# Kernel optimization log

Hardware: AMD Instinct MI355X
Metric: run time of the kernel (lower is better)

## Reference

```python
import math
import jax
import jax.numpy as jnp
from jax import lax

D_MODEL = 1024
BATCH = 32
SEQ = 256
DEPTH = 4
DEC_BATCH = 8
DEC_SEQ = 1024
PAST_LEN = 512

GRID_W = 64
EPS = 1e-6
N_EVEN = (DEPTH + 1) // 2
N_ODD = DEPTH // 2
SSD_HEADS = 16
SSD_HEAD_DIM = 64
D_SSD = SSD_HEADS * SSD_HEAD_DIM
SSD_GROUPS = 2
SSD_STATE = 64
SSD_CONV_W = 4
SSD_CHUNK = 128
SSD_CONV_CH = D_SSD + 2 * SSD_GROUPS * SSD_STATE
ATT_HEADS = 8
ATT_HALF_DIM = 64
ATT_V_DIM = 2 * ATT_HALF_DIM
D_ATT = ATT_HEADS * ATT_V_DIM
Q_BLOCK = 128
ROPE_THETA = 10000.0
AXIS_ROT_DIM = ATT_HALF_DIM // 2
D_RNN = 1024
RNN_BLOCKS = 16
RNN_BLOCK_W = D_RNN // RNN_BLOCKS
RNN_CONV_W = 4
RG_C = 8.0
D_FF = 2816
FFN_CONV_W = 3
D_IN_EVEN = D_SSD + SSD_CONV_CH + 2 * SSD_HEADS + 3 * D_ATT
D_IN_ODD = 2 * D_RNN


def rmsnorm(x, g):
    xf = x.astype(jnp.float32)
    y = xf * lax.rsqrt(jnp.mean(xf * xf, axis=-1, keepdims=True) + EPS)
    return (y * g.astype(jnp.float32)).astype(x.dtype)


def modulate(h, shift, scale):
    return h * (1.0 + scale) + shift


def ada_params(cvec, w_mod, b_mod):
    m = jax.nn.silu(cvec) @ w_mod + b_mod
    return jnp.split(m[:, None, :], 6, axis=-1)


def dwconv_centred(x, w, b):
    width = w.shape[0]
    left = width // 2
    right = width - 1 - left
    n = x.shape[1]
    xp = jnp.pad(x, ((0, 0), (left, right), (0, 0)))
    y = xp[:, 0:n] * w[0]
    for k in range(1, width):
        y = y + xp[:, k:k + n] * w[k]
    return y + b


def axial_rope_tables(n, dtype):
    rows = n // GRID_W
    row = jnp.repeat(jnp.arange(rows, dtype=jnp.float32), GRID_W)
    col = jnp.tile(jnp.arange(GRID_W, dtype=jnp.float32), rows)
    freqs = ROPE_THETA ** (-jnp.arange(0, AXIS_ROT_DIM, 2, dtype=jnp.float32) / AXIS_ROT_DIM)

    def tab(pos):
        ang = (pos[:, None] * freqs)[:, None, None, :]
        return jnp.cos(ang).astype(dtype), jnp.sin(ang).astype(dtype)

    cos_r, sin_r = tab(row)
    cos_c, sin_c = tab(col)
    return (cos_r, sin_r, cos_c, sin_c)


def rope_half(x, cos, sin):
    x1, x2 = jnp.split(x, 2, axis=-1)
    return jnp.concatenate([x1 * cos - x2 * sin, x1 * sin + x2 * cos], axis=-1)


def apply_axial_rope(x, tables):
    cos_r, sin_r, cos_c, sin_c = tables
    x_row, x_col = jnp.split(x, 2, axis=-1)
    return jnp.concatenate([rope_half(x_row, cos_r, sin_r), rope_half(x_col, cos_c, sin_c)], axis=-1)


def diff_attention(q, k, v, lam):
    b, nq, nh = q.shape[0], q.shape[1], q.shape[2]
    nb = nq // Q_BLOCK
    scale = ATT_HALF_DIM ** -0.5
    qb = jnp.moveaxis(q.reshape(b, nb, Q_BLOCK, nh, 2, ATT_HALF_DIM), 1, 0)

    def block(qi):
        s = jnp.einsum('bqhcd,bkhcd->bhcqk', qi, k, preferred_element_type=jnp.float32) * scale
        p = jax.nn.softmax(s, axis=-1)
        pd = (p[:, :, 0] - lam * p[:, :, 1]).astype(v.dtype)
        return jnp.einsum('bhqk,bkhe->bqhe', pd, v)

    o = lax.map(block, qb)
    return jnp.moveaxis(o, 0, 1).reshape(b, nq, nh, v.shape[-1])


def ssd_chunk_scan(x, dt, a, bm, cm, h0):
    f32 = jnp.float32
    b, n, nh, p = x.shape
    g, ns = bm.shape[2], bm.shape[3]
    hg = nh // g
    nc = n // SSD_CHUNK
    xc = x.reshape(b, nc, SSD_CHUNK, g, hg, p).astype(f32)
    dtc = dt.reshape(b, nc, SSD_CHUNK, g, hg)
    bc = bm.reshape(b, nc, SSD_CHUNK, g, ns).astype(f32)
    cc = cm.reshape(b, nc, SSD_CHUNK, g, ns).astype(f32)
    acs = jnp.cumsum(dtc * a.reshape(g, hg), axis=2)
    seg = acs[:, :, :, None] - acs[:, :, None, :]
    tril = jnp.tril(jnp.ones((SSD_CHUNK, SSD_CHUNK), dtype=bool))[:, :, None, None]
    lmat = jnp.exp(jnp.where(tril, seg, -jnp.inf))
    xdt = xc * dtc[..., None]
    cb = jnp.einsum('bcqgn,bckgn->bcqkg', cc, bc)
    y_diag = jnp.einsum('bcqkg,bcqkgh,bckghp->bcqghp', cb, lmat, xdt)
    decay_end = jnp.exp(acs[:, :, -1:] - acs)
    states = jnp.einsum('bckgn,bckgh,bckghp->bcghpn', bc, decay_end, xdt)
    chunk_decay = jnp.exp(acs[:, :, -1])

    def step(h, inp):
        dec, st = inp
        return dec[..., None, None] * h + st, h

    h_fin, prev = lax.scan(step, h0.reshape(b, g, hg, p, ns).astype(f32),
                           (jnp.moveaxis(chunk_decay, 1, 0), jnp.moveaxis(states, 1, 0)))
    prev = jnp.moveaxis(prev, 0, 1)
    y_off = jnp.einsum('bcqgn,bcghpn,bcqgh->bcqghp', cc, prev, jnp.exp(acs))
    y = (y_diag + y_off).reshape(b, n, nh, p).astype(x.dtype)
    return y, h_fin.reshape(b, nh, p, ns).astype(h0.dtype)


def ssd_bidirectional(xs, dt_raw, bm, cm, a_log, dt_bias, h0f, h0b):
    f32 = jnp.float32

    def flip(t):
        return jnp.flip(t, axis=1)

    a = -jnp.exp(a_log.astype(f32))
    dt_f = jax.nn.softplus(dt_raw[..., :SSD_HEADS].astype(f32) + dt_bias[0].astype(f32))
    dt_b = jax.nn.softplus(dt_raw[..., SSD_HEADS:].astype(f32) + dt_bias[1].astype(f32))
    y_f, h_f = ssd_chunk_scan(xs, dt_f, a[0], bm, cm, h0f)
    y_b, h_b = ssd_chunk_scan(flip(xs), flip(dt_b), a[1], flip(bm), flip(cm), h0b)
    return y_f + flip(y_b), h_f, h_b


def linear_scan(a, u, h0):
    u = u.at[:, 0].add(a[:, 0] * h0)

    def combine(lo, hi):
        return (lo[0] * hi[0], hi[0] * lo[1] + hi[1])

    _, h = lax.associative_scan(combine, (a, u), axis=1)
    return h, h[:, -1]


def rglru_direction(xr, wa, ba, wx, bx, lam, h0, reverse):
    f32 = jnp.float32
    b, n, _ = xr.shape
    xb = xr.reshape(b, n, RNN_BLOCKS, RNN_BLOCK_W)
    r = jax.nn.sigmoid(jnp.einsum('blnk,nkj->blnj', xb, wa).reshape(b, n, D_RNN) + ba)
    i = jax.nn.sigmoid(jnp.einsum('blnk,nkj->blnj', xb, wx).reshape(b, n, D_RNN) + bx)
    log_a = -RG_C * r.astype(f32) * jax.nn.softplus(-lam.astype(f32))
    a = jnp.exp(log_a)
    u = jnp.sqrt(-jnp.expm1(2.0 * log_a)) * (i * xr).astype(f32)
    if reverse:
        a, u = jnp.flip(a, axis=1), jnp.flip(u, axis=1)
    hseq, hlast = linear_scan(a, u, h0.astype(f32))
    if reverse:
        hseq = jnp.flip(hseq, axis=1)
    return hseq.astype(xr.dtype), hlast.astype(h0.dtype)


def even_mixer(h, w_in, conv_w, conv_b, a_log, dt_bias, d_skip, norm_g, lam_p, sub_g, w_out,
               lam_init, rope, ctx):
    b, n, _ = h.shape
    gn = SSD_GROUPS * SSD_STATE
    c1 = D_SSD
    c2 = c1 + SSD_CONV_CH
    c3 = c2 + 2 * SSD_HEADS
    c4 = c3 + D_ATT
    c5 = c4 + D_ATT
    z, xbc, dt_raw, q, k, v = jnp.split(h @ w_in, [c1, c2, c3, c4, c5], axis=-1)
    xbc = jax.nn.silu(dwconv_centred(xbc, conv_w, conv_b))
    xs, bm, cm = jnp.split(xbc, [D_SSD, D_SSD + gn], axis=-1)
    xs = xs.reshape(b, n, SSD_HEADS, SSD_HEAD_DIM)
    bm = bm.reshape(b, n, SSD_GROUPS, SSD_STATE)
    cm = cm.reshape(b, n, SSD_GROUPS, SSD_STATE)
    if ctx is None:
        h0f = jnp.zeros((b, SSD_HEADS, SSD_HEAD_DIM, SSD_STATE), h.dtype)
        h0b = h0f
    else:
        h0f, h0b = ctx[2], ctx[3]
    y, hf, hb = ssd_bidirectional(xs, dt_raw, bm, cm, a_log, dt_bias, h0f, h0b)
    y = y + d_skip[:, None] * xs
    y = rmsnorm(y.reshape(b, n, D_SSD) * jax.nn.silu(z), norm_g)
    q = q.reshape(b, n, ATT_HEADS, 2, ATT_HALF_DIM)
    k = k.reshape(b, n, ATT_HEADS, 2, ATT_HALF_DIM)
    v = v.reshape(b, n, ATT_HEADS, ATT_V_DIM)
    lp = lam_p.astype(jnp.float32)
    lam = jnp.exp(jnp.sum(lp[0] * lp[1])) - jnp.exp(jnp.sum(lp[2] * lp[3])) + lam_init
    if ctx is None:
        o = diff_attention(q, k, v, lam)
    else:
        q = apply_axial_rope(q, rope)
        k = apply_axial_rope(k, rope)
        o = diff_attention(q, jnp.concatenate([ctx[0], k], axis=1),
                           jnp.concatenate([ctx[1], v], axis=1), lam)
    o = rmsnorm(o, sub_g) * (1.0 - lam_init)
    out = jnp.concatenate([y, o.reshape(b, n, D_ATT)], axis=-1) @ w_out
    return out, (k, v, hf, hb)


def odd_mixer(h, w_in, conv_w, conv_b, wa, ba, wx, bx, lam, w_out, ctx):
    b = h.shape[0]
    gate, xr = jnp.split(h @ w_in, 2, axis=-1)
    xr = dwconv_centred(xr, conv_w, conv_b)
    if ctx is None:
        h0f = jnp.zeros((b, D_RNN), h.dtype)
        h0b = h0f
    else:
        h0f, h0b = ctx
    yf, hf = rglru_direction(xr, wa[0], ba[0], wx[0], bx[0], lam[0], h0f, False)
    yb, hb = rglru_direction(xr, wa[1], ba[1], wx[1], bx[1], lam[1], h0b, True)
    y = (yf + yb) * jax.nn.gelu(gate)
    return y @ w_out, (hf, hb)


def conv_ffn(h, w_up, conv_w, conv_b, w_down):
    u = dwconv_centred(h @ w_up, conv_w, conv_b)
    val, g = jnp.split(u, 2, axis=-1)
    return (jax.nn.silu(g) * val) @ w_down


def setup_inputs(seed: int = 0) -> dict:
    key = jax.random.key(seed)
    keys = iter(jax.random.split(key, 48))
    f32 = jnp.float32
    D = D_MODEL
    ne, no = N_EVEN, N_ODD

    def nrm(shape, scale):
        return jax.random.normal(next(keys), shape, f32) * scale

    def unif(shape, lo, hi):
        return jax.random.uniform(next(keys), shape, f32, lo, hi)

    dt0 = jnp.exp(unif((ne, 2, SSD_HEADS), math.log(1e-3), math.log(1e-1)))
    a_lru = unif((no, 2, D_RNN), 0.9, 0.999) ** (1.0 / RG_C)
    return {
# ... rest of the reference not shown
```

## Files before the change

### kernel.hip

```cpp
#include <hip/hip_runtime.h>
#include <hip/hip_cooperative_groups.h>
#include <cstdio>
#include <cstdint>
namespace cg = cooperative_groups;
#ifndef EN_G1
#define EN_G1 1
#endif
#ifndef EN_G2
#define EN_G2 1
#endif
#ifndef EN_G3
#define EN_G3 1
#endif
#ifndef REP_SSD
#define REP_SSD 1
#endif
#ifndef REP_ATTN
#define REP_ATTN 1
#endif
#ifndef REP_LRU
#define REP_LRU 1
#endif
#ifndef REP_ELT
#define REP_ELT 1
// ... 623 lines not shown
        }
        const float rstd = rsqrtf(wave_sum(ss, lane) * (1.f / D) + EPS);
        if (MODE == 0) {
            const int cond = m < NPROMPT ? 0 : 1 + ((m - NPROMPT) >> 10);
            const float* mp = mod_l + (size_t)cond * 6144 + shift_chunk * 1024;
#pragma unroll
            for (int jx = 0; jx < 4; ++jx) { const f32x4 sh = *(const f32x4*)(mp + 4 * lane + 256 * jx), sc = *(const f32x4*)(mp + 1024 + 4 * lane + 256 * jx);
                const f32x4 y = v[jx] * rstd * gv[jx]; const f32x4 hh = y * (sc + 1.f) + sh;
                u32x2 w; w.x = cvt_pk_bf16(hh.x, hh.y); w.y = cvt_pk_bf16(hh.z, hh.w);
                *(u32x2*)(hout + (size_t)m * D + 4 * lane + 256 * jx) = w; }
        } else {
#pragma unroll
            for (int jx = 0; jx < 4; ++jx) *(f32x4*)(X + (size_t)m * D + 4 * lane + 256 * jx) = v[jx] * rstd * gv[jx];
        }
    }
}

__device__ __forceinline__ void first_rows(const float* xp, const float* xs, float* X, const float* g, const float* mod0, bf16_t* XG, float* PART) {
    const int tid_ = opaque_tid(), lane = tid_ & 63, gw = blockIdx.x * 8 + (tid_ >> 6), NGW = gridDim.x * 8;
    f32x4 gv[4];
#pragma unroll
    for (int jx = 0; jx < 4; ++jx) gv[jx] = *(const f32x4*)(g + 4 * lane + 256 * jx);
    for (int m = gw; m < NTOK; m += NGW) {
        const float* src = m < NPROMPT ? xp + (size_t)m * D : xs + (size_t)(m - NPROMPT) * D;
        f32x4 v[4]; float ss = 0.f;
#pragma unroll
        for (int jx = 0; jx < 4; ++jx) { v[jx] = *(const f32x4*)(src + 4 * lane + 256 * jx); ss += (v[jx].x * v[jx].x + v[jx].y * v[jx].y) + (v[jx].z * v[jx].z + v[jx].w * v[jx].w); }
        ss = wave_sum(ss, lane);
        const int cond = m < NPROMPT ? 0 : 1 + ((m - NPROMPT) >> 10);
        const float* scp = mod0 + (size_t)cond * 6144 + 1024;
#pragma unroll
        for (int jx = 0; jx < 4; ++jx) { const f32x4 sc = *(const f32x4*)(scp + 4 * lane + 256 * jx); const f32x4 xg = v[jx] * gv[jx] * (sc + 1.f);
            u32x2 w; w.x = cvt_pk_bf16(xg.x, xg.y); w.y = cvt_pk_bf16(xg.z, xg.w); *(u32x2*)(XG + (size_t)m * D + 4 * lane + 256 * jx) = w; }
        if (lane < 4) *(f32x4*)(PART + (size_t)m * 16 + 4 * lane) = (f32x4){lane == 0 ? ss : 0.f, 0.f, 0.f, 0.f};
    }
}
__device__ __forceinline__ void sb_gemv_phase(const float* MODp, const bf16_t* WT, int nrows, int lmod, int chunk, float* out, int ostr) {
    const int tid_ = opaque_tid(), lane = tid_ & 63, gw = blockIdx.x * 8 + (tid_ >> 6), NGW = gridDim.x * 8;
    float sh[9][16];
#pragma unroll
    for (int ci = 0; ci < 9; ++ci) { const float* sp = MODp + ((size_t)lmod * 9 + ci) * 6144 + chunk * 1024 + 16 * lane;
#pragma unroll
        for (int q4 = 0; q4 < 4; ++q4) { const f32x4 t = *(const f32x4*)(sp + 4 * q4); sh[ci][4 * q4] = t.x; sh[ci][4 * q4 + 1] = t.y; sh[ci][4 * q4 + 2] = t.z; sh[ci][4 * q4 + 3] = t.w; } }
    for (int n = gw; n < nrows; n += NGW) {
        float w[16]; unpack8(*(const u32x4*)(WT + (size_t)n * 1024 + 16 * lane), w); unpack8(*(const u32x4*)(WT + (size_t)n * 1024 + 16 * lane + 8), w + 8);
        float r[9];
#pragma unroll
        for (int ci = 0; ci < 9; ++ci) { float a = 0.f;
#pragma unroll
            for (int e = 0; e < 16; ++e) a += sh[ci][e] * w[e];
            r[ci] = wave_sum(a, lane); }
        if (lane == 0) {
#pragma unroll
            for (int ci = 0; ci < 9; ++ci) out[(size_t)ci * ostr + n] = r[ci]; }
    }
}

__device__ __forceinline__ void ffn_act_phase(const bf16_t* U, const float* cw, const float* cb, bf16_t* A2) {
    const int gtid = blockIdx.x * 512 + opaque_tid(), nthreads = gridDim.x * 512;
    constexpr int NCG = NFF / 8, RUN = 16, NRUN = NTOK / RUN;
    for (int it = gtid; it < NCG * NRUN; it += nthreads) {
        const int cg8 = it % NCG, run = it / NCG, t0 = run * RUN, col = cg8 * 8;
        const int Lm = t0 < NPROMPT ? 255 : 1023;
        const bool first = (t0 & Lm) == 0, last = ((t0 + RUN) & Lm) == 0;
        float wv[3][8], wg[3][8], bv[8], bg[8];
#pragma unroll
        for (int k = 0; k < 3; ++k) {
#pragma unroll
            for (int e = 0; e < 8; ++e) { wv[k][e] = cw[k * NFF2 + col + e]; wg[k][e] = cw[k * NFF2 + NFF + col + e]; } }
#pragma unroll
        for (int e = 0; e < 8; ++e) { bv[e] = cb[col + e]; bg[e] = cb[NFF + col + e]; }
        float pv[8], pg[8], cv[8], cgv[8], nv[8], ng[8];
        const bf16_t* base = U + (size_t)t0 * NFF2 + 256 * (col >> 7) + (col & 127);
        if (first) {
#pragma unroll
            for (int e = 0; e < 8; ++e) { pv[e] = 0.f; pg[e] = 0.f; } }
        else { unpack8(*(const u32x4*)(base - NFF2), pv); unpack8(*(const u32x4*)(base - NFF2 + 128), pg); }
        unpack8(*(const u32x4*)base, cv); unpack8(*(const u32x4*)(base + 128), cgv);
        for (int i = 0; i < RUN; ++i) {
            if (i == RUN - 1 && last) {
#pragma unroll
                for (int e = 0; e < 8; ++e) { nv[e] = 0.f; ng[e] = 0.f; } }
            else { const bf16_t* nb = base + (size_t)(i + 1) * NFF2; unpack8(*(const u32x4*)nb, nv); unpack8(*(const u32x4*)(nb + 128), ng); }
            float o[8];
#pragma unroll
            for (int e = 0; e < 8; ++e) { const float val = bv[e] + wv[0][e] * pv[e] + wv[1][e] * cv[e] + wv[2][e] * nv[e];
                const float gg = bg[e] + wg[0][e] * pg[e] + wg[1][e] * cgv[e] + wg[2][e] * ng[e]; o[e] = siluf_(gg) * val; }
            *(u32x4*)(A2 + (size_t)(t0 + i) * NFF + col) = pack8(o);
#pragma unroll
            for (int e = 0; e < 8; ++e) { pv[e] = cv[e]; pg[e] = cgv[e]; cv[e] = nv[e]; cgv[e] = ng[e]; }
        }
    }
}

__device__ __forceinline__ void ssd_gate_phase(const bf16_t* YF, const bf16_t* YB, const bf16_t* P1, const float* ng, bf16_t* A2) {
    const int tid_ = opaque_tid(), lane = tid_ & 63, gw = blockIdx.x * 8 + (tid_ >> 6), NGW = gridDim.x * 8;
    for (int m = gw; m < NTOK; m += NGW) {
        float v[2][8]; float ss = 0.f;
#pragma unroll
        for (int jx = 0; jx < 2; ++jx) { const int c = 8 * lane + 512 * jx; float a[8], b[8], z[8];
            unpack8(*(const u32x4*)(YF + (size_t)m * D + c), a); unpack8(*(const u32x4*)(YB + (size_t)m * D + c), b); unpack8(*(const u32x4*)(P1 + (size_t)m * NIN_E + c), z);
#pragma unroll
            for (int e = 0; e < 8; ++e) { const float y = (a[e] + b[e]) * siluf_(z[e]); v[jx][e] = y; ss += y * y; } }
        const float rstd = rsqrtf(wave_sum(ss, lane) * (1.f / D) + EPS);
#pragma unroll
        for (int jx = 0; jx < 2; ++jx) { const int c = 8 * lane + 512 * jx; float o[8];
#pragma unroll
            for (int e = 0; e < 8; ++e) o[e] = v[jx][e] * rstd * ng[c + e];
            *(u32x4*)(A2 + (size_t)m * 2048 + c) = pack8(o); }
    }
}
__device__ __forceinline__ void lru_gate_phase(const bf16_t* YF, const bf16_t* YB, const bf16_t* P1, bf16_t* A2) {
    const int gtid = blockIdx.x * 512 + opaque_tid(), nthreads = gridDim.x * 512;
    for (int it = gtid; it < NTOK * 128; it += nthreads) {
        const int m = it >> 7, c = (it & 127) * 8; float a[8], b[8], gt[8], o[8];
        unpack8(*(const u32x4*)(YF + (size_t)m * D + c), a); unpack8(*(const u32x4*)(YB + (size_t)m * D + c), b); unpack8(*(const u32x4*)(P1 + (size_t)m * 2048 + c), gt);
#pragma unroll
        for (int e = 0; e < 8; ++e) o[e] = (a[e] + b[e]) * gelu_tanh(gt[e]);
        *(u32x4*)(A2 + (size_t)m * D + c) = pack8(o);
    }
}


__device__ __forceinline__ void cache_to_bf16(const float* ck, const float* cv, int j, bf16_t* KC) {
    const int gtid = blockIdx.x * 512 + opaque_tid(), nthreads = gridDim.x * 512;
    for (int it = gtid; it < 2 * 524288; it += nthreads) {
        const int which = it >= 524288, r = it & 524287, b = r >> 16, e8 = r & 65535;
        const float* src = (which ? cv : ck) + ((size_t)(b * 2 + j) * 524288 + (size_t)e8 * 8);
        const f32x4 a = *(const f32x4*)src, c = *(const f32x4*)(src + 4);
        u32x4 w; w.x = cvt_pk_bf16(a.x, a.y); w.y = cvt_pk_bf16(a.z, a.w); w.z = cvt_pk_bf16(c.x, c.y); w.w = cvt_pk_bf16(c.z, c.w);
        *(u32x4*)(KC + (size_t)which * 4194304 + (size_t)b * 524288 + (size_t)e8 * 8) = w;
    }
}

__device__ __forceinline__ void ssd_unit(LAS unsigned char* lds, const bf16_t* P1, const float* DT, int seqrow0, int Lseq, int bidx, bool sample, int h, int j,
                                         const float* conv_w, const float* conv_b, const float* a_log, const float* dt_bias, const float* ssd_d,
                                         const float* st_f, const float* st_b, float* out_f, float* out_b, bf16_t* YF, bf16_t* YB) {
    const int tid = opaque_tid(), wave = __builtin_amdgcn_readfirstlane(tid >> 6), dir = wave >> 2, wq = wave & 3, tg = tid & 255;
    int lane = tid & 63, l15 = lane & 15, lq = lane >> 4;
    LAS unsigned char* base = lds + dir * 65536;
    LAS unsigned char* Cs = base, *Bs = base + 9216, *BTw = base + 18432, *XTs = base + 27648, *Ms = base + 36864;
    const int g = h >> 3;
    const float Aneg = -__expf(a_log[j * 32 + dir * 16 + h]); const float dtb = dt_bias[j * 32 + dir * 16 + h]; const float Dh = ssd_d[j * 16 + h];
    f32x4 Hacc[4];
    {
        const float* st = (dir == 0 ? st_f : st_b) + ((size_t)(bidx * 2 + j) * 16 + h) * 4096;
#pragma unroll
        for (int ni = 0; ni < 4; ++ni)
#pragma unroll
            for (int jj = 0; jj < 4; ++jj) Hacc[ni][jj] = sample ? st[(16 * wq + lq * 4 + jj) * 64 + 16 * ni + l15] : 0.f;
    }
    bf16_t* Y = dir == 0 ? YF : YB;
    const int nch = Lseq >> 6;
    const int a = wq;
    const int cgp = a == 0 ? (lane >> 3) : (lane & 7), run = a == 0 ? (lane & 7) : (lane >> 3);
    const int chan = (a == 0 ? h * 64 : (a == 1 ? 1024 + g * 64 : 1152 + g * 64)) + cgp * 8;
    float dtraw = 0.f;
    u32x4 raw[11];
#define SSD_LOADRAW(ci) do { if (wq < 3) { const int c_ = dir == 0 ? (ci) : nch - 1 - (ci); const int tl0_ = 64 * c_ + 8 * run; \
        _Pragma("unroll") for (int r = 0; r < 11; ++r) { const int tt = tl0_ - 2 + r; \
            raw[r] = (tt >= 0 && tt < Lseq) ? *(const u32x4*)(P1 + (size_t)(seqrow0 + tt) * NIN_E + COL_XBC + chan) : (u32x4){0u, 0u, 0u, 0u}; } } } while (0)
#define SSD_ISSUE(ci) do { const int c_ = dir == 0 ? (ci) : nch - 1 - (ci); const int tb_ = seqrow0 + 64 * c_; \
        if (wq == 0) dtraw = DT[(size_t)(tb_ + lane) * 32 + dir * 16 + h]; } while (0)
#define SSD_PREP(buf) do { LAS unsigned char* Hs_ = base + 46080 + 9216 * (buf); \
        _Pragma("unroll") for (int ni = 0; ni < 4; ++ni) _Pragma("unroll") for (int jj = 0; jj < 4; ++jj) \
            *(LAS unsigned short*)(Hs_ + ((16 * wq + lq * 4 + jj) * 72 + 16 * ni + l15) * 2) = f2bf(Hacc[ni][jj]); \
        if (wq == 0) { const float dtv = softplusf_(dtraw + dtb); const float da = dtv * Aneg; float ps = da; \
            _Pragma("unroll") for (int o = 1; o < 64; o <<= 1) { const float t = shfl_idx_l(ps, lane >= o ? lane - o : lane); if (lane >= o) ps += t; } \
            const float total = shfl_idx_l(ps, 63); \
            ((LAS float*)(base + 64512 + 512 * (buf)))[lane] = dtv; ((LAS float*)(base + 64768 + 512 * (buf)))[lane] = dir == 0 ? ps : (total - ps + da); } } while (0)
    LDS_BARRIER();
    SSD_ISSUE(0);
    SSD_PREP(0);
    SSD_LOADRAW(0);
    for (int i = 0; i < nch; ++i) {
        asm volatile("" : "+v"(lane), "+v"(l15), "+v"(lq));
        const int c = dir == 0 ? i : nch - 1 - i; const int tb = seqrow0 + 64 * c; const int buf = i & 1;
        LAS unsigned char* Hs = base + 46080 + 9216 * buf; LAS float* dts = (LAS float*)(base + 64512 + 512 * buf); LAS float* acss = (LAS float*)(base + 64768 + 512 * buf);
        LDS_BARRIER();
        const float acs_last = acss[dir == 0 ? 63 : 0];
        if (wq < 3) {
            float wv[4][8], bv[8];
            { int chan_ = chan; asm volatile("" : "+v"(chan_));
#pragma unroll
              for (int jj = 0; jj < 4; ++jj) { const float* wp = conv_w + (size_t)(j * 4 + jj) * 1280 + chan_; const f32x4 w0 = *(const f32x4*)wp, w1 = *(const f32x4*)(wp + 4);
                wv[jj][0] = w0.x; wv[jj][1] = w0.y; wv[jj][2] = w0.z; wv[jj][3] = w0.w; wv[jj][4] = w1.x; wv[jj][5] = w1.y; wv[jj][6] = w1.z; wv[jj][7] = w1.w; }
              const f32x4 b0 = *(const f32x4*)(conv_b + j * 1280 + chan_), b1 = *(const f32x4*)(conv_b + j * 1280 + chan_ + 4);
              bv[0] = b0.x; bv[1] = b0.y; bv[2] = b0.z; bv[3] = b0.w; bv[4] = b1.x; bv[5] = b1.y; bv[6] = b1.z; bv[7] = b1.w; }
            unsigned pk[8][4];
            float r0[8], r1[8], r2[8], vp[8];
            unpack8(raw[0], r0); unpack8(raw[1], r1); unpack8(raw[2], r2);
#pragma unroll
            for (int tk = 0; tk < 8; ++tk) {
                float r3[8], v[8];
                unpack8(raw[tk + 3], r3);
#pragma unroll
                for (int e = 0; e < 8; ++e) { const float xx = bv[e] + wv[0][e] * r0[e] + wv[1][e] * r1[e] + wv[2][e] * r2[e] + wv[3][e] * r3[e]; v[e] = xx * __builtin_amdgcn_rcpf(1.f + __expf(-xx)); }
                const int k = 8 * run + tk;
                if (a == 1) { *(LAS u32x4*)(Bs + (k * 72 + cgp * 8) * 2) = pack8(v); const float wk = __expf(acs_last - acss[k]) * dts[k];
#pragma unroll
                    for (int e = 0; e < 8; ++e) v[e] *= wk; }
                else if (a == 2) *(LAS u32x4*)(Cs + (k * 72 + cgp * 8) * 2) = pack8(v);
                if (tk & 1) {
#pragma unroll
                    for (int e = 0; e < 8; ++e) pk[e][tk >> 1] = cvt_pk_bf16(vp[e], v[e]);
                } else {
#pragma unroll
                    for (int e = 0; e < 8; ++e) vp[e] = v[e];
                }
#pragma unroll
                for (int e = 0; e < 8; ++e) { r0[e] = r1[e]; r1[e] = r2[e]; r2[e] = r3[e]; }
                asm volatile("" ::: "memory");
            }
            const int k0r = 8 * run, tpos0 = (k0r & 32) | ((k0r & 8) << 1) | ((k0r & 16) >> 2);
            if (a < 2) { LAS unsigned char* dstT = a == 0 ? XTs : BTw;
#pragma unroll
                for (int e = 0; e < 8; ++e) { *(LAS u32x2*)(dstT + ((cgp * 8 + e) * 72 + tpos0) * 2) = (u32x2){pk[e][0], pk[e][1]}; *(LAS u32x2*)(dstT + ((cgp * 8 + e) * 72 + tpos0 + 8) * 2) = (u32x2){pk[e][2], pk[e][3]}; } }
        }
        if (i + 1 < nch) { SSD_ISSUE(i + 1); SSD_LOADRAW(i + 1); }
        LDS_BARRIER();
        const int q = 16 * wq + l15; const float acs_q = acss[q];
        unsigned mp[4][2];
        {
            bf16x8 cf[2];
#pragma unroll
            for (int kk = 0; kk < 2; ++kk) cf[kk] = lds_frag(Cs + (q * 72 + 32 * kk + lq * 8) * 2);
#pragma unroll
            for (int ni = 0; ni < 4; ++ni) { f32x4 gt = {0.f, 0.f, 0.f, 0.f};
#pragma unroll
                for (int kk = 0; kk < 2; ++kk) gt = MFMA16(lds_frag(Bs + ((16 * ni + l15) * 72 + 32 * kk + lq * 8) * 2), cf[kk], gt);
                float mv[4];
#pragma unroll
                for (int jj = 0; jj < 4; ++jj) { const int k = 16 * ni + 4 * lq + jj; const bool ok = dir == 0 ? (k <= q) : (k >= q);
                    mv[jj] = ok ? gt[jj] * __expf(acs_q - acss[k]) * dts[k] : 0.f; }
                mp[ni][0] = cvt_pk_bf16(mv[0], mv[1]); mp[ni][1] = cvt_pk_bf16(mv[2], mv[3]); }
        }
        {
            bf16x8 mf[2], cf[2];
#pragma unroll
            for (int kk = 0; kk < 2; ++kk) { mf[kk] = __builtin_bit_cast(bf16x8, (u32x4){mp[2 * kk][0], mp[2 * kk][1], mp[2 * kk + 1][0], mp[2 * kk + 1][1]}); cf[kk] = lds_frag(Cs + (q * 72 + 32 * kk + lq * 8) * 2); }
            const float eq = __expf(acs_q); const int qpos = (q & 32) | ((q & 12) << 1) | ((q & 16) >> 2) | (q & 3);
#pragma unroll
            for (int ni = 0; ni < 4; ++ni) { f32x4 yd = {0.f, 0.f, 0.f, 0.f}, yo = yd;
#pragma unroll
                for (int kk = 0; kk < 2; ++kk) { yd = MFMA16(lds_frag(XTs + ((16 * ni + l15) * 72 + 32 * kk + lq * 8) * 2), mf[kk], yd);
                                                 yo = MFMA16(lds_frag(Hs + ((16 * ni + l15) * 72 + 32 * kk + lq * 8) * 2), cf[kk], yo); }
                float yv[4];
#pragma unroll
                for (int jj = 0; jj < 4; ++jj) { yv[jj] = yd[jj] + eq * yo[jj];
                    if (dir == 0) yv[jj] += Dh * bf2f(*(const LAS unsigned short*)(XTs + ((16 * ni + 4 * lq + jj) * 72 + qpos) * 2)); }
                u32x2 w; w.x = cvt_pk_bf16(yv[0], yv[1]); w.y = cvt_pk_bf16(yv[2], yv[3]);
                *(u32x2*)(Y + (size_t)(tb + q) * D + h * 64 + 16 * ni + 4 * lq) = w; }
        }
        {
            const float decay = __expf(acs_last);
            bf16x8 xf[2];
#pragma unroll
            for (int kk = 0; kk < 2; ++kk) xf[kk] = lds_frag(XTs + ((16 * wq + l15) * 72 + 32 * kk + lq * 8) * 2);
#pragma unroll
            for (int ni = 0; ni < 4; ++ni) { Hacc[ni] = Hacc[ni] * decay;
#pragma unroll
                for (int kk = 0; kk < 2; ++kk) Hacc[ni] = MFMA16(xf[kk], lds_frag(BTw + ((16 * ni + l15) * 72 + 32 * kk + lq * 8) * 2), Hacc[ni]); }
        }
        if (i + 1 < nch) SSD_PREP(buf ^ 1);
    }
#undef SSD_LOADRAW
#undef SSD_ISSUE
#undef SSD_PREP
    if (!sample) {
        float* o = (dir == 0 ? out_f : out_b) + ((size_t)(bidx * 2 + j) * 16 + h) * 4096;
#pragma unroll
        for (int ni = 0; ni < 4; ++ni)
#pragma unroll
            for (int jj = 0; jj < 4; ++jj) o[(16 * wq + lq * 4 + jj) * 64 + 16 * ni + l15] = Hacc[ni][jj];
    }
}

__device__ __forceinline__ void lru_unit(LAS unsigned char* lds, const bf16_t* P1, int seqrow0, int Lseq, int bidx, bool sample, int kb, int jo, const bf16_t* LRUW,
                                         const float* conv_w, const float* conv_b, const float* ba, const float* bx, const float* lam,
                                         const float* st_f, const float* st_b, float* out_f, float* out_b, bf16_t* YF, bf16_t* YB) {
    const int tid = opaque_tid(), wave = __builtin_amdgcn_readfirstlane(tid >> 6), lane = tid & 63, dir = wave >> 2, wq = wave & 3, tg = tid & 255, l15 = lane & 15, lq = lane >> 4;
    LAS unsigned char* base = lds + dir * 65536;
    LAS unsigned char* XC = base, *WA = base + 9216, *WX = base + 18432;
    LAS float* As = (LAS float*)(base + 27648); LAS float* Us = (LAS float*)(base + 44288);
    LDS_BARRIER();
#pragma unroll
    for (int which = 0; which < 2; ++which) {
        const bf16_t* src = LRUW + ((size_t)((jo * 2 + dir) * 2 + which) * 16 + kb) * 4096;
        LAS unsigned char* dst = which == 0 ? WA : WX;
#pragma unroll
        for (int it = 0; it < 2; ++it) { const int idx = it * 256 + tg, r = idx >> 3, cc = idx & 7;
            *(LAS u32x4*)(dst + (r * 72 + cc * 8) * 2) = *(const u32x4*)(src + r * 64 + cc * 8); }
    }
    float bav[4], bxv[4], spl[4];
#pragma unroll
    for (int ni = 0; ni < 4; ++ni) { const int ch = kb * 64 + 16 * ni + l15; bav[ni] = ba[(jo * 2 + dir) * 1024 + ch]; bxv[ni] = bx[(jo * 2 + dir) * 1024 + ch]; spl[ni] = -8.f * softplusf_(-lam[(jo * 2 + dir) * 1024 + ch]); }
    float hst = 0.f;
    if (sample && tg < 64) hst = (dir == 0 ? st_f : st_b)[(size_t)(bidx * 2 + jo) * 1024 + kb * 64 + tg];
    bf16_t* Y = dir == 0 ? YF : YB;
    const int ntile = Lseq >> 6;
    u32x4 rawl[2][4];
#define LRU_ISSUE(ti) do { const int c_ = dir == 0 ? (ti) : ntile - 1 - (ti); const int tb_ = seqrow0 + 64 * c_; \
        _Pragma("unroll") for (int it = 0; it < 2; ++it) { const int idx = it * 256 + tg, k = idx >> 3, cgp = idx & 7; const int tl = tb_ + k - seqrow0; \
            _Pragma("unroll") for (int jj = 0; jj < 4; ++jj) { const int tt = tl - 2 + jj; \
                rawl[it][jj] = (tt >= 0 && tt < Lseq) ? *(const u32x4*)(P1 + (size_t)(seqrow0 + tt) * 2048 + 1024 + kb * 64 + cgp * 8) : (u32x4){0u, 0u, 0u, 0u}; } } } while (0)
    LRU_ISSUE(0);
    for (int i = 0; i < ntile; ++i) {
        const int c = dir == 0 ? i : ntile - 1 - i; const int tb = seqrow0 + 64 * c;
        LDS_BARRIER();
#pragma unroll
        for (int it = 0; it < 2; ++it) {
            const int idx = it * 256 + tg, k = idx >> 3, cgp = idx & 7; const int chan = kb * 64 + cgp * 8;
            float av[8];
            { const f32x4 b0 = *(const f32x4*)(conv_b + jo * 1024 + chan), b1 = *(const f32x4*)(conv_b + jo * 1024 + chan + 4);
              av[0] = b0.x; av[1] = b0.y; av[2] = b0.z; av[3] = b0.w; av[4] = b1.x; av[5] = b1.y; av[6] = b1.z; av[7] = b1.w; }
#pragma unroll
            for (int jj = 0; jj < 4; ++jj) { float r[8]; unpack8(rawl[it][jj], r);
                    const float* wp = conv_w + (size_t)(jo * 4 + jj) * 1024 + chan; const f32x4 w0 = *(const f32x4*)wp, w1 = *(const f32x4*)(wp + 4);
                    av[0] += w0.x * r[0]; av[1] += w0.y * r[1]; av[2] += w0.z * r[2]; av[3] += w0.w * r[3]; av[4] += w1.x * r[4]; av[5] += w1.y * r[5]; av[6] += w1.z * r[6]; av[7] += w1.w * r[7]; }
            *(LAS u32x4*)(XC + (k * 72 + cgp * 8) * 2) = pack8(av);
        }
        if (i + 1 < ntile) LRU_ISSUE(i + 1);
        LDS_BARRIER();
        {
            bf16x8 xf[2];
#pragma unroll
            for (int kk = 0; kk < 2; ++kk) xf[kk] = lds_frag(XC + ((16 * wq + l15) * 72 + 32 * kk + lq * 8) * 2);
#pragma unroll
            for (int ni = 0; ni < 4; ++ni) { f32x4 ra = {0.f, 0.f, 0.f, 0.f}, ri = ra;
#pragma unroll
                for (int kk = 0; kk < 2; ++kk) { ra = MFMA16(xf[kk], lds_frag(WA + ((16 * ni + l15) * 72 + 32 * kk + lq * 8) * 2), ra);
                                                 ri = MFMA16(xf[kk], lds_frag(WX + ((16 * ni + l15) * 72 + 32 * kk + lq * 8) * 2), ri); }
#pragma unroll
                for (int jj = 0; jj < 4; ++jj) { const int tok = 16 * wq + 4 * lq + jj, ch = 16 * ni + l15;
                    const float r = __builtin_amdgcn_rcpf(1.f + __expf(-(ra[jj] + bav[ni]))), ig = __builtin_amdgcn_rcpf(1.f + __expf(-(ri[jj] + bxv[ni])));
                    const float log_a = spl[ni] * r; const float a = __expf(log_a);
                    const float xc = bf2f(*(const LAS unsigned short*)(XC + (tok * 72 + ch) * 2));
                    const float uu = __builtin_amdgcn_sqrtf(fmaxf(1.f - a * a, 0.f)) * (ig * xc);
                    As[tok * 65 + ch] = a; Us[tok * 65 + ch] = uu; }
            }
        }
        LDS_BARRIER();
        if (tg < 64) {
#pragma unroll 8
            for (int s = 0; s < 64; ++s) { const int tok = dir == 0 ? s : 63 - s;
                hst = As[tok * 65 + tg] * hst + Us[tok * 65 + tg];
                Us[tok * 65 + tg] = hst; }
        }
        LDS_BARRIER();
#pragma unroll
        for (int it = 0; it < 2; ++it) { const int idx = it * 256 + tg, tok = idx >> 3, c8 = idx & 7; float o[8];
#pragma unroll
            for (int e = 0; e < 8; ++e) o[e] = Us[tok * 65 + c8 * 8 + e];
            *(u32x4*)(Y + (size_t)(tb + tok) * D + kb * 64 + c8 * 8) = pack8(o); }
    }
#undef LRU_ISSUE
    if (!sample && tg < 64) (dir == 0 ? out_f : out_b)[(size_t)(bidx * 2 + jo) * 1024 + kb * 64 + tg] = hst;
}

__device__ __forceinline__ void attn_unit(LAS unsigned char* lds, const bf16_t* P1, const bf16_t* cacheK, const bf16_t* cacheV, int seqrow0, int nkc, int nkn, int qrow, int h,
                                          const float* lp, float lam_init, const float* sub_g, bf16_t* A2) {
    const int tid = opaque_tid(), wave = __builtin_amdgcn_readfirstlane(tid >> 6), lane = tid & 63, comp = wave >> 2, wq = wave & 3, l15 = lane & 15, lq = lane >> 4;
    LAS unsigned char* Ks = lds; LAS unsigned char* VT = lds + 17408; LAS unsigned char* Pw = lds + 35840 + wave * 4608; LAS float* O1 = (LAS float*)(lds + 73728);
    bf16x8 qf[2][2];
    {
        const bf16_t* qb = P1 + (size_t)(qrow + 32 * wq) * NIN_E + COL_Q + h * 128 + comp * 64;
#pragma unroll
        for (int mi = 0; mi < 2; ++mi)
#pragma unroll
            for (int kk = 0; kk < 2; ++kk) qf[mi][kk] = *(const bf16x8*)(qb + (size_t)(16 * mi + l15) * NIN_E + 32 * kk + lq * 8);
    }
    float m_run[2] = {-1e30f, -1e30f}, l_run[2] = {0.f, 0.f};
    f32x4 oT[2][8];
#pragma unroll
    for (int mi = 0; mi < 2; ++mi)
#pragma unroll
        for (int ei = 0; ei < 8; ++ei) oT[mi][ei] = (f32x4){0.f, 0.f, 0.f, 0.f};
    const int ntile = (nkc + nkn) >> 6;
    const int sk = tid >> 3, sc0 = (tid & 7) * 16;
    const int vkey = tid & 63, vc0 = (tid >> 6) * 16, vpos = (vkey & 32) | ((vkey & 12) << 1) | ((vkey & 16) >> 2) | (vkey & 3);
    u32x4 pk0, pk1, pv0, pv1;
#define ATT_PREFETCH(T) do { const int key0_ = (T) * 64; \
        const bf16_t* kp_ = key0_ < nkc ? cacheK + (size_t)(key0_ + sk) * 1024 + h * 128 + sc0 : P1 + (size_t)(seqrow0 + key0_ - nkc + sk) * NIN_E + COL_K + h * 128 + sc0; \
        const bf16_t* vp_ = key0_ < nkc ? cacheV + (size_t)(key0_ + vkey) * 1024 + h * 128 + vc0 : P1 + (size_t)(seqrow0 + key0_ - nkc + vkey) * NIN_E + COL_V + h * 128 + vc0; \
        pk0 = *(const u32x4*)kp_; pk1 = *(const u32x4*)(kp_ + 8); pv0 = *(const u32x4*)vp_; pv1 = *(const u32x4*)(vp_ + 8); } while (0)
    ATT_PREFETCH(0);
    for (int tile = 0; tile < ntile; ++tile) {
        LDS_BARRIER();
        {
            *(LAS u32x4*)(Ks + (sk * 136 + sc0) * 2) = pk0; *(LAS u32x4*)(Ks + (sk * 136 + sc0 + 8) * 2) = pk1;
            const unsigned vw[8] = {pv0.x, pv0.y, pv0.z, pv0.w, pv1.x, pv1.y, pv1.z, pv1.w};
#pragma unroll
            for (int e = 0; e < 8; ++e) { *(LAS unsigned short*)(VT + ((vc0 + 2 * e) * 72 + vpos) * 2) = (unsigned short)(vw[e] & 0xffffu); *(LAS unsigned short*)(VT + ((vc0 + 2 * e + 1) * 72 + vpos) * 2) = (unsigned short)(vw[e] >> 16); }
        }
        LDS_BARRIER();
        if (tile + 1 < ntile) ATT_PREFETCH(tile + 1);
        f32x4 st[2][4];
#pragma unroll
        for (int ni = 0; ni < 4; ++ni) {
            bf16x8 kf[2];
#pragma unroll
            for (int kk = 0; kk < 2; ++kk) kf[kk] = lds_frag(Ks + ((16 * ni + l15) * 136 + comp * 64 + 32 * kk + lq * 8) * 2);
#pragma unroll
            for (int mi = 0; mi < 2; ++mi) { f32x4 s = {0.f, 0.f, 0.f, 0.f};
#pragma unroll
                for (int kk = 0; kk < 2; ++kk) s = MFMA16(kf[kk], qf[mi][kk], s);
                st[mi][ni] = s; }
        }
        float mnew[2]; bool changed = false;
#pragma unroll
        for (int mi = 0; mi < 2; ++mi) {
            float mx = -1e30f;
#pragma unroll
            for (int ni = 0; ni < 4; ++ni)
#pragma unroll
                for (int jj = 0; jj < 4; ++jj) mx = fmaxf(mx, st[mi][ni][jj]);
            mx = x16_max(mx); mx = x32_max(mx);
            mnew[mi] = mx > m_run[mi] + 8.f ? mx : m_run[mi];
            changed = changed || (mnew[mi] != m_run[mi]);
        }
        if (__builtin_amdgcn_ballot_w64(changed) != 0ull) {
#pragma unroll
            for (int mi = 0; mi < 2; ++mi) { const float alpha = __builtin_amdgcn_exp2f(m_run[mi] - mnew[mi]); m_run[mi] = mnew[mi]; l_run[mi] *= alpha;
#pragma unroll
                for (int ei = 0; ei < 8; ++ei) oT[mi][ei] = oT[mi][ei] * alpha; }
        }
        unsigned pp[2][4][2];
#pragma unroll
        for (int mi = 0; mi < 2; ++mi) {
            float ls = 0.f;
#pragma unroll
            for (int ni = 0; ni < 4; ++ni) { float pv[4];
#pragma unroll
                for (int jj = 0; jj < 4; ++jj) { pv[jj] = __builtin_amdgcn_exp2f(st[mi][ni][jj] - m_run[mi]); ls += pv[jj]; }
                pp[mi][ni][0] = cvt_pk_bf16(pv[0], pv[1]); pp[mi][ni][1] = cvt_pk_bf16(pv[2], pv[3]); }
            l_run[mi] += ls;
        }
#pragma unroll
        for (int kk = 0; kk < 2; ++kk) {
            bf16x8 pa[2];
#pragma unroll
            for (int mi = 0; mi < 2; ++mi) pa[mi] = __builtin_bit_cast(bf16x8, (u32x4){pp[mi][2 * kk][0], pp[mi][2 * kk][1], pp[mi][2 * kk + 1][0], pp[mi][2 * kk + 1][1]});
#pragma unroll
            for (int ei = 0; ei < 8; ++ei) { const bf16x8 vb = lds_frag(VT + ((16 * ei + l15) * 72 + 32 * kk + lq * 8) * 2);
#pragma unroll
                for (int mi = 0; mi < 2; ++mi) oT[mi][ei] = MFMA16(vb, pa[mi], oT[mi][ei]); }
        }
        CBAR();
    }
#pragma unroll
    for (int mi = 0; mi < 2; ++mi) { float l = l_run[mi]; l = x16_sum(l); l = x32_sum(l); const float inv = 1.f / l;
#pragma unroll
        for (int ei = 0; ei < 8; ++ei) oT[mi][ei] = oT[mi][ei] * inv; }
#undef ATT_PREFETCH
    const float lam = __expf(wave_sum(lp[lane] * lp[64 + lane], lane)) - __expf(wave_sum(lp[128 + lane] * lp[192 + lane], lane)) + lam_init;
    const float oscale = 1.f - lam_init;
    if (comp == 1) {
#pragma unroll
        for (int mi = 0; mi < 2; ++mi)
#pragma unroll
            for (int ei = 0; ei < 8; ++ei) *(LAS f32x4*)(O1 + (32 * wq + 16 * mi + l15) * 132 + 16 * ei + 4 * lq) = oT[mi][ei];
    }
    __syncthreads();
    if (comp == 0) {
#pragma unroll
        for (int mi = 0; mi < 2; ++mi) { float ss = 0.f;
#pragma unroll
            for (int ei = 0; ei < 8; ++ei) { const f32x4 o1 = *(const LAS f32x4*)(O1 + (32 * wq + 16 * mi + l15) * 132 + 16 * ei + 4 * lq); const f32x4 o = oT[mi][ei] - o1 * lam; oT[mi][ei] = o;
                ss += (o.x * o.x + o.y * o.y) + (o.z * o.z + o.w * o.w); }
            ss = x16_sum(ss); ss = x32_sum(ss);
            const float rstd = rsqrtf(ss * (1.f / 128.f) + EPS) * oscale;
// ... 263 lines not shown
```

Baseline: 3.480 ms.

## Split SSD conv prep across all eight waves and hoist LRU conv weights

The SSD chunk loop's causal conv + SiLU preprocessing, previously done by 3 of 4 waves per direction on 8-token runs with an 11-row register prefetch, is now spread over 12 half-run work items across all 8 waves, including cross-direction work by waves 4-7. Each item handles 4 tokens with a 7-row load issued inside the loop. The prefetch of the next chunk's raw rows is dropped. In the LRU kernel the conv weights and bias are loaded once into registers before the tile loop instead of on every tile. This trades load/compute overlap for better wave balance and less register pressure.

```diff
diff --git a/kernel.hip b/kernel.hip
--- a/kernel.hip
+++ b/kernel.hip
@@ -799,14 +799,7 @@
     }
     bf16_t* Y = dir == 0 ? YF : YB;
     const int nch = Lseq >> 6;
-    const int a = wq;
-    const int cgp = a == 0 ? (lane >> 3) : (lane & 7), run = a == 0 ? (lane & 7) : (lane >> 3);
-    const int chan = (a == 0 ? h * 64 : (a == 1 ? 1024 + g * 64 : 1152 + g * 64)) + cgp * 8;
     float dtraw = 0.f;
-    u32x4 raw[11];
-#define SSD_LOADRAW(ci) do { if (wq < 3) { const int c_ = dir == 0 ? (ci) : nch - 1 - (ci); const int tl0_ = 64 * c_ + 8 * run; \
-        _Pragma("unroll") for (int r = 0; r < 11; ++r) { const int tt = tl0_ - 2 + r; \
-            raw[r] = (tt >= 0 && tt < Lseq) ? *(const u32x4*)(P1 + (size_t)(seqrow0 + tt) * NIN_E + COL_XBC + chan) : (u32x4){0u, 0u, 0u, 0u}; } } } while (0)
 #define SSD_ISSUE(ci) do { const int c_ = dir == 0 ? (ci) : nch - 1 - (ci); const int tb_ = seqrow0 + 64 * c_; \
         if (wq == 0) dtraw = DT[(size_t)(tb_ + lane) * 32 + dir * 16 + h]; } while (0)
 #define SSD_PREP(buf) do { LAS unsigned char* Hs_ = base + 46080 + 9216 * (buf); \
@@ -819,35 +812,48 @@
     LDS_BARRIER();
     SSD_ISSUE(0);
     SSD_PREP(0);
-    SSD_LOADRAW(0);
     for (int i = 0; i < nch; ++i) {
         asm volatile("" : "+v"(lane), "+v"(l15), "+v"(lq));
         const int c = dir == 0 ? i : nch - 1 - i; const int tb = seqrow0 + 64 * c; const int buf = i & 1;
         LAS unsigned char* Hs = base + 46080 + 9216 * buf; LAS float* dts = (LAS float*)(base + 64512 + 512 * buf); LAS float* acss = (LAS float*)(base + 64768 + 512 * buf);
         LDS_BARRIER();
         const float acs_last = acss[dir == 0 ? 63 : 0];
-        if (wq < 3) {
+#pragma unroll
+        for (int hi = 0; hi < 2; ++hi) {
+            if (hi == 1 && wave >= 4) break;
+            const int hr = wave < 4 ? 3 * wave + hi : 3 * (wave - 4) + 2;
+            const int rdir = hr >= 6 ? 1 : 0, a = (hr - 6 * rdir) >> 1, th = hr & 1;
+            const int cgp = a == 0 ? (lane >> 3) : (lane & 7), run = a == 0 ? (lane & 7) : (lane >> 3);
+            const int chan = (a == 0 ? h * 64 : (a == 1 ? 1024 + g * 64 : 1152 + g * 64)) + cgp * 8;
+            LAS unsigned char* rb = lds + rdir * 65536;
+            const LAS float* rdts = (const LAS float*)(rb + 64512 + 512 * buf); const LAS float* racs = (const LAS float*)(rb + 64768 + 512 * buf);
+            const int rc = rdir == 0 ? i : nch - 1 - i;
+            const float racs_last = racs[rdir == 0 ? 63 : 0];
+            const int tl0 = 64 * rc + 8 * run + 4 * th;
+            u32x4 raw[7];
+#pragma unroll
+            for (int r = 0; r < 7; ++r) { const int tt = tl0 - 2 + r;
+                raw[r] = (tt >= 0 && tt < Lseq) ? *(const u32x4*)(P1 + (size_t)(seqrow0 + tt) * NIN_E + COL_XBC + chan) : (u32x4){0u, 0u, 0u, 0u}; }
             float wv[4][8], bv[8];
-            { int chan_ = chan; asm volatile("" : "+v"(chan_));
-#pragma unroll
-              for (int jj = 0; jj < 4; ++jj) { const float* wp = conv_w + (size_t)(j * 4 + jj) * 1280 + chan_; const f32x4 w0 = *(const f32x4*)wp, w1 = *(const f32x4*)(wp + 4);
+#pragma unroll
+            for (int jj = 0; jj < 4; ++jj) { const float* wp = conv_w + (size_t)(j * 4 + jj) * 1280 + chan; const f32x4 w0 = *(const f32x4*)wp, w1 = *(const f32x4*)(wp + 4);
                 wv[jj][0] = w0.x; wv[jj][1] = w0.y; wv[jj][2] = w0.z; wv[jj][3] = w0.w; wv[jj][4] = w1.x; wv[jj][5] = w1.y; wv[jj][6] = w1.z; wv[jj][7] = w1.w; }
-              const f32x4 b0 = *(const f32x4*)(conv_b + j * 1280 + chan_), b1 = *(const f32x4*)(conv_b + j * 1280 + chan_ + 4);
+            { const f32x4 b0 = *(const f32x4*)(conv_b + j * 1280 + chan), b1 = *(const f32x4*)(conv_b + j * 1280 + chan + 4);
               bv[0] = b0.x; bv[1] = b0.y; bv[2] = b0.z; bv[3] = b0.w; bv[4] = b1.x; bv[5] = b1.y; bv[6] = b1.z; bv[7] = b1.w; }
-            unsigned pk[8][4];
+            unsigned pk[8][2];
             float r0[8], r1[8], r2[8], vp[8];
             unpack8(raw[0], r0); unpack8(raw[1], r1); unpack8(raw[2], r2);
 #pragma unroll
-            for (int tk = 0; tk < 8; ++tk) {
+            for (int tk = 0; tk < 4; ++tk) {
                 float r3[8], v[8];
                 unpack8(raw[tk + 3], r3);
 #pragma unroll
                 for (int e = 0; e < 8; ++e) { const float xx = bv[e] + wv[0][e] * r0[e] + wv[1][e] * r1[e] + wv[2][e] * r2[e] + wv[3][e] * r3[e]; v[e] = xx * __builtin_amdgcn_rcpf(1.f + __expf(-xx)); }
-                const int k = 8 * run + tk;
-                if (a == 1) { *(LAS u32x4*)(Bs + (k * 72 + cgp * 8) * 2) = pack8(v); const float wk = __expf(acs_last - acss[k]) * dts[k];
+                const int k = 8 * run + 4 * th + tk;
+                if (a == 1) { *(LAS u32x4*)(rb + 9216 + (k * 72 + cgp * 8) * 2) = pack8(v); const float wk = __expf(racs_last - racs[k]) * rdts[k];
 #pragma unroll
                     for (int e = 0; e < 8; ++e) v[e] *= wk; }
-                else if (a == 2) *(LAS u32x4*)(Cs + (k * 72 + cgp * 8) * 2) = pack8(v);
+                else if (a == 2) *(LAS u32x4*)(rb + (k * 72 + cgp * 8) * 2) = pack8(v);
                 if (tk & 1) {
 #pragma unroll
                     for (int e = 0; e < 8; ++e) pk[e][tk >> 1] = cvt_pk_bf16(vp[e], v[e]);
@@ -859,12 +865,12 @@
                 for (int e = 0; e < 8; ++e) { r0[e] = r1[e]; r1[e] = r2[e]; r2[e] = r3[e]; }
                 asm volatile("" ::: "memory");
             }
-            const int k0r = 8 * run, tpos0 = (k0r & 32) | ((k0r & 8) << 1) | ((k0r & 16) >> 2);
-            if (a < 2) { LAS unsigned char* dstT = a == 0 ? XTs : BTw;
-#pragma unroll
-                for (int e = 0; e < 8; ++e) { *(LAS u32x2*)(dstT + ((cgp * 8 + e) * 72 + tpos0) * 2) = (u32x2){pk[e][0], pk[e][1]}; *(LAS u32x2*)(dstT + ((cgp * 8 + e) * 72 + tpos0 + 8) * 2) = (u32x2){pk[e][2], pk[e][3]}; } }
-        }
-        if (i + 1 < nch) { SSD_ISSUE(i + 1); SSD_LOADRAW(i + 1); }
+            const int k0r = 8 * run, tpos = ((k0r & 32) | ((k0r & 8) << 1) | ((k0r & 16) >> 2)) + 8 * th;
+            if (a < 2) { LAS unsigned char* dstT = rb + (a == 0 ? 27648 : 18432);
+#pragma unroll
+                for (int e = 0; e < 8; ++e) *(LAS u32x2*)(dstT + ((cgp * 8 + e) * 72 + tpos) * 2) = (u32x2){pk[e][0], pk[e][1]}; }
+        }
+        if (i + 1 < nch) SSD_ISSUE(i + 1);
         LDS_BARRIER();
         const int q = 16 * wq + l15; const float acs_q = acss[q];
         unsigned mp[4][2];
@@ -911,7 +917,6 @@
         }
         if (i + 1 < nch) SSD_PREP(buf ^ 1);
     }
-#undef SSD_LOADRAW
 #undef SSD_ISSUE
 #undef SSD_PREP
     if (!sample) {
@@ -952,18 +957,22 @@
             _Pragma("unroll") for (int jj = 0; jj < 4; ++jj) { const int tt = tl - 2 + jj; \
                 rawl[it][jj] = (tt >= 0 && tt < Lseq) ? *(const u32x4*)(P1 + (size_t)(seqrow0 + tt) * 2048 + 1024 + kb * 64 + cgp * 8) : (u32x4){0u, 0u, 0u, 0u}; } } } while (0)
     LRU_ISSUE(0);
+    f32x4 cwv[4][2], cbv[2];
+    { const int chan = kb * 64 + (tg & 7) * 8;
+#pragma unroll
+      for (int jj = 0; jj < 4; ++jj) { const float* wp = conv_w + (size_t)(jo * 4 + jj) * 1024 + chan; cwv[jj][0] = *(const f32x4*)wp; cwv[jj][1] = *(const f32x4*)(wp + 4); }
+      cbv[0] = *(const f32x4*)(conv_b + jo * 1024 + chan); cbv[1] = *(const f32x4*)(conv_b + jo * 1024 + chan + 4); }
     for (int i = 0; i < ntile; ++i) {
         const int c = dir == 0 ? i : ntile - 1 - i; const int tb = seqrow0 + 64 * c;
         LDS_BARRIER();
 #pragma unroll
         for (int it = 0; it < 2; ++it) {
-            const int idx = it * 256 + tg, k = idx >> 3, cgp = idx & 7; const int chan = kb * 64 + cgp * 8;
+            const int idx = it * 256 + tg, k = idx >> 3, cgp = idx & 7;
             float av[8];
-            { const f32x4 b0 = *(const f32x4*)(conv_b + jo * 1024 + chan), b1 = *(const f32x4*)(conv_b + jo * 1024 + chan + 4);
-              av[0] = b0.x; av[1] = b0.y; av[2] = b0.z; av[3] = b0.w; av[4] = b1.x; av[5] = b1.y; av[6] = b1.z; av[7] = b1.w; }
+            av[0] = cbv[0].x; av[1] = cbv[0].y; av[2] = cbv[0].z; av[3] = cbv[0].w; av[4] = cbv[1].x; av[5] = cbv[1].y; av[6] = cbv[1].z; av[7] = cbv[1].w;
 #pragma unroll
             for (int jj = 0; jj < 4; ++jj) { float r[8]; unpack8(rawl[it][jj], r);
-                    const float* wp = conv_w + (size_t)(jo * 4 + jj) * 1024 + chan; const f32x4 w0 = *(const f32x4*)wp, w1 = *(const f32x4*)(wp + 4);
+                    const f32x4 w0 = cwv[jj][0], w1 = cwv[jj][1];
                     av[0] += w0.x * r[0]; av[1] += w0.y * r[1]; av[2] += w0.z * r[2]; av[3] += w0.w * r[3]; av[4] += w1.x * r[4]; av[5] += w1.y * r[5]; av[6] += w1.z * r[6]; av[7] += w1.w * r[7]; }
             *(LAS u32x4*)(XC + (k * 72 + cgp * 8) * 2) = pack8(av);
         }
```

Measured after the change: 3.466 ms. Within noise of the previous version (-0.4%).
